# Optimization experiments

Hardware: AMD Instinct MI355X
Metric: run time of the kernel (lower is better)

## Reference

```python
import math
import jax, jax.numpy as jnp
from jax import lax
import numpy as np

D_MODEL = 1024
BATCH = 32
SEQ = 2048
DEPTH = 2

HEAD_DIM = 64
NSA_HEADS = 4
DIFF_HEADS = 4
FOX_HEADS = 8
NSA_WIDTH = NSA_HEADS * HEAD_DIM
DIFF_WIDTH = DIFF_HEADS * HEAD_DIM
FOX_WIDTH = FOX_HEADS * HEAD_DIM
MIX_WIDTH = NSA_WIDTH + DIFF_WIDTH + FOX_WIDTH
NSA_KV_HEADS = 1
NSA_GROUP = NSA_HEADS // NSA_KV_HEADS
NSA_BRANCHES = 3
CMP_BLOCK = 32
CMP_STRIDE = 16
CMP_HIDDEN = 256
SLC_BLOCK = 64
SLC_TOPK = 16
WINDOW = 512
DIFF_QK_DIM = HEAD_DIM // 2
DIFF_V_DIM = HEAD_DIM
D_FF = 2752
PLE_DIM = 256
ROPE_THETA = 10000.0
QUERY_BLOCK = 128
SLC_QUERY_BLOCK = 32
LN_EPS = 1e-5
NEG_BIG = -1e30
DEEPNORM_ALPHA = (2.0 * DEPTH) ** 0.25
DEEPNORM_BETA = (8.0 * DEPTH) ** -0.25
IN_SPLITS = (
    NSA_WIDTH,
    6 * NSA_KV_HEADS * HEAD_DIM,
    NSA_BRANCHES * NSA_HEADS,
    2 * DIFF_HEADS * DIFF_QK_DIM,
    2 * DIFF_HEADS * DIFF_QK_DIM,
    DIFF_HEADS * DIFF_V_DIM,
    FOX_WIDTH, FOX_WIDTH, FOX_WIDTH,
    FOX_HEADS,
)
IN_COLS = sum(IN_SPLITS)


def layer_norm(x, g, b):
    xf = x.astype(jnp.float32)
    mu = jnp.mean(xf, axis=-1, keepdims=True)
    var = jnp.mean(jnp.square(xf - mu), axis=-1, keepdims=True)
    return ((xf - mu) * lax.rsqrt(var + LN_EPS) * g.astype(jnp.float32) + b.astype(jnp.float32)).astype(x.dtype)


def rope(x, pos):
    d = x.shape[-1]
    inv = ROPE_THETA ** (-jnp.arange(0, d, 2, dtype=jnp.float32) / d)
    ang = pos.astype(jnp.float32)[:, None] * inv[None, :]
    cos = jnp.cos(ang)[:, None, :]
    sin = jnp.sin(ang)[:, None, :]
    xf = x.astype(jnp.float32)
    x1, x2 = xf[..., : d // 2], xf[..., d // 2:]
    return jnp.concatenate([x1 * cos - x2 * sin, x2 * cos + x1 * sin], axis=-1).astype(x.dtype)


def swiglu(x, w_gate, w_up, w_down):
    return (jax.nn.silu(x @ w_gate) * (x @ w_up)) @ w_down


def masked_softmax(s, mask):
    p = jax.nn.softmax(jnp.where(mask, s.astype(jnp.float32), NEG_BIG), axis=-1)
    return jnp.where(mask, p, 0.0)


def sweep(fn, n_blocks):
    out = jnp.moveaxis(lax.map(fn, jnp.arange(n_blocks)), 0, 1)
    return out.reshape((out.shape[0], -1) + out.shape[3:])


def cmp_to_slc_matrix(n_cmp, n_slc):
    c0 = np.arange(n_cmp) * CMP_STRIDE
    s0 = np.arange(n_slc) * SLC_BLOCK
    m = (c0[:, None] < s0[None, :] + SLC_BLOCK) & (c0[:, None] + CMP_BLOCK > s0[None, :])
    return jnp.asarray(m.astype(np.float32))


def nsa_attention(q, k_cmp, v_cmp, k_slc, v_slc, k_win, v_win, gates, pos_k, pos_v, phi_k1, phi_k2, phi_v1, phi_v2):
    B, S = q.shape[0], q.shape[1]
    scale = HEAD_DIM ** -0.5
    t = jnp.arange(S)
    n_cmp = (S - CMP_BLOCK) // CMP_STRIDE + 1
    starts = jnp.arange(n_cmp) * CMP_STRIDE
    idx = starts[:, None] + jnp.arange(CMP_BLOCK)[None, :]

    def compress(kv, pe, w1, w2):
        blk = kv[:, idx] + pe[:, None, :]
        blk = jnp.transpose(blk, (0, 1, 3, 2, 4)).reshape(B, n_cmp, NSA_KV_HEADS, CMP_BLOCK * HEAD_DIM)
        return jax.nn.gelu(blk @ w1) @ w2

    block_end = starts + CMP_BLOCK - 1
    kc = rope(compress(k_cmp, pos_k, phi_k1, phi_k2), block_end)
    vc = compress(v_cmp, pos_v, phi_v1, phi_v2)
    mask_c = block_end[None, :] <= t[:, None]
    s_c = jnp.einsum('bthgd,bchd->bhgtc', q, kc) * scale
    p_c = masked_softmax(s_c, mask_c)
    o_cmp = jnp.einsum('bhgtc,bchd->bthgd', p_c.astype(vc.dtype), vc)
    n_slc = S // SLC_BLOCK
    top = min(SLC_TOPK, n_slc)
    imp = jnp.sum(p_c, axis=2) @ cmp_to_slc_matrix(n_cmp, n_slc)
    j = jnp.arange(n_slc)[None, :]
    blk_t = (t // SLC_BLOCK)[:, None]
    forced = (j == 0) | (j == blk_t) | (j == blk_t - 1)
    valid = j * SLC_BLOCK <= t[:, None]
    score = jnp.where(forced, 1e9, jnp.where(valid, imp, -1.0))
    _, sel = lax.top_k(score, top)
    sel = jnp.transpose(sel, (0, 2, 1, 3))
    k_blk = jnp.transpose(k_slc.reshape(B, n_slc, SLC_BLOCK, NSA_KV_HEADS, HEAD_DIM), (0, 3, 1, 2, 4))
    v_blk = jnp.transpose(v_slc.reshape(B, n_slc, SLC_BLOCK, NSA_KV_HEADS, HEAD_DIM), (0, 3, 1, 2, 4))
    b_idx = jnp.arange(B)[:, None, None, None]
    h_idx = jnp.arange(NSA_KV_HEADS)[None, None, :, None]

    def slc_block(i):
        t0 = i * SLC_QUERY_BLOCK
        qb = lax.dynamic_slice_in_dim(q, t0, SLC_QUERY_BLOCK, axis=1)
        sb = lax.dynamic_slice_in_dim(sel, t0, SLC_QUERY_BLOCK, axis=1)
        kg = k_blk[b_idx, h_idx, sb]
        vg = v_blk[b_idx, h_idx, sb].reshape(B, SLC_QUERY_BLOCK, NSA_KV_HEADS, top * SLC_BLOCK, HEAD_DIM)
        key_pos = sb[..., None] * SLC_BLOCK + jnp.arange(SLC_BLOCK)
        tq = t0 + jnp.arange(SLC_QUERY_BLOCK)
        mask = (key_pos <= tq[None, :, None, None, None]).reshape(B, SLC_QUERY_BLOCK, NSA_KV_HEADS, 1, top * SLC_BLOCK)
        s = jnp.einsum('bqhgd,bqhkld->bqhgkl', qb, kg) * scale
        p = masked_softmax(s.reshape(B, SLC_QUERY_BLOCK, NSA_KV_HEADS, NSA_GROUP, top * SLC_BLOCK), mask)
        return jnp.einsum('bqhgn,bqhnd->bqhgd', p.astype(vg.dtype), vg)

    o_slc = sweep(slc_block, S // SLC_QUERY_BLOCK)
    k_pad = jnp.pad(k_win, ((0, 0), (WINDOW, 0), (0, 0), (0, 0)))
    v_pad = jnp.pad(v_win, ((0, 0), (WINDOW, 0), (0, 0), (0, 0)))

    def win_block(i):
        t0 = i * QUERY_BLOCK
        qb = lax.dynamic_slice_in_dim(q, t0, QUERY_BLOCK, axis=1)
        kb = lax.dynamic_slice_in_dim(k_pad, t0, WINDOW + QUERY_BLOCK, axis=1)
        vb = lax.dynamic_slice_in_dim(v_pad, t0, WINDOW + QUERY_BLOCK, axis=1)
        key_pos = t0 - WINDOW + jnp.arange(WINDOW + QUERY_BLOCK)
        tq = (t0 + jnp.arange(QUERY_BLOCK))[:, None]
        mask = (key_pos[None, :] <= tq) & (key_pos[None, :] > tq - WINDOW) & (key_pos[None, :] >= 0)
        s = jnp.einsum('bqhgd,bkhd->bhgqk', qb, kb) * scale
        p = masked_softmax(s, mask)
        return jnp.einsum('bhgqk,bkhd->bqhgd', p.astype(vb.dtype), vb)

    o_win = sweep(win_block, S // QUERY_BLOCK)
    out = gates[..., 0:1] * o_cmp + gates[..., 1:2] * o_slc + gates[..., 2:3] * o_win
    return out.reshape(B, S, NSA_WIDTH)


def diff_attention(q, k, v, lam_params, subln_g, lambda_init):
    B, S = q.shape[0], q.shape[1]
    lp = lam_params.astype(jnp.float32)
    lam = jnp.exp(jnp.sum(lp[0] * lp[1])) - jnp.exp(jnp.sum(lp[2] * lp[3])) + lambda_init
    scale = DIFF_QK_DIM ** -0.5
    kpos = jnp.arange(S)

    def block(i):
        t0 = i * QUERY_BLOCK
        qb = lax.dynamic_slice_in_dim(q, t0, QUERY_BLOCK, axis=1)
        mask = kpos[None, :] <= (t0 + jnp.arange(QUERY_BLOCK))[:, None]
        s = jnp.einsum('bqhcd,bkhcd->bhcqk', qb, k) * scale
        p = masked_softmax(s, mask)
        a = p[:, :, 0] - lam * p[:, :, 1]
        return jnp.einsum('bhqk,bkhd->bqhd', a.astype(v.dtype), v)

    o = sweep(block, S // QUERY_BLOCK).astype(jnp.float32)
    o = o * lax.rsqrt(jnp.mean(jnp.square(o), axis=-1, keepdims=True) + LN_EPS) * subln_g.astype(jnp.float32)
    o = o * (1.0 - lambda_init)
    return o.astype(v.dtype).reshape(B, S, DIFF_WIDTH)


def forgetting_attention(q, k, v, f_logit):
    B, S = q.shape[0], q.shape[1]
    c = jnp.cumsum(jax.nn.log_sigmoid(f_logit.astype(jnp.float32)), axis=1)
    cT = jnp.transpose(c, (0, 2, 1))
    scale = HEAD_DIM ** -0.5
    kpos = jnp.arange(S)

    def block(i):
        t0 = i * QUERY_BLOCK
        qb = lax.dynamic_slice_in_dim(q, t0, QUERY_BLOCK, axis=1)
        cq = lax.dynamic_slice_in_dim(cT, t0, QUERY_BLOCK, axis=2)
        mask = kpos[None, :] <= (t0 + jnp.arange(QUERY_BLOCK))[:, None]
        s = jnp.einsum('bqhd,bkhd->bhqk', qb, k).astype(jnp.float32) * scale + (cq[..., :, None] - cT[..., None, :])
        p = masked_softmax(s, mask)
        return jnp.einsum('bhqk,bkhd->bqhd', p.astype(v.dtype), v)

    return sweep(block, S // QUERY_BLOCK).reshape(B, S, FOX_WIDTH)


def hybrid_mixer(x, w_in, fox_b_f, nsa_pos_k, nsa_pos_v, nsa_phi_k1, nsa_phi_k2, nsa_phi_v1, nsa_phi_v2,
                 diff_lambda, diff_subln_g, w_out, lambda_init):
    B, S, _ = x.shape
    pos = jnp.arange(S, dtype=jnp.int32)
    proj = x @ w_in
    offsets = np.cumsum(IN_SPLITS)[:-1].tolist()
    nsa_q, nsa_kv, nsa_g, diff_q, diff_k, diff_v, fox_q, fox_k, fox_v, fox_f = jnp.split(proj, offsets, axis=-1)
    q = rope(nsa_q.reshape(B, S, NSA_HEADS, HEAD_DIM), pos).reshape(B, S, NSA_KV_HEADS, NSA_GROUP, HEAD_DIM)
    kv = nsa_kv.reshape(B, S, 6, NSA_KV_HEADS, HEAD_DIM)
    gates = jax.nn.sigmoid(nsa_g.reshape(B, S, NSA_KV_HEADS, NSA_GROUP, NSA_BRANCHES))
    o_nsa = nsa_attention(q, kv[:, :, 0], kv[:, :, 1], rope(kv[:, :, 2], pos), kv[:, :, 3],
                          rope(kv[:, :, 4], pos), kv[:, :, 5], gates,
                          nsa_pos_k, nsa_pos_v, nsa_phi_k1, nsa_phi_k2, nsa_phi_v1, nsa_phi_v2)
    dq = rope(diff_q.reshape(B, S, 2 * DIFF_HEADS, DIFF_QK_DIM), pos).reshape(B, S, DIFF_HEADS, 2, DIFF_QK_DIM)
    dk = rope(diff_k.reshape(B, S, 2 * DIFF_HEADS, DIFF_QK_DIM), pos).reshape(B, S, DIFF_HEADS, 2, DIFF_QK_DIM)
    o_diff = diff_attention(dq, dk, diff_v.reshape(B, S, DIFF_HEADS, DIFF_V_DIM), diff_lambda, diff_subln_g, lambda_init)
    o_fox = forgetting_attention(fox_q.reshape(B, S, FOX_HEADS, HEAD_DIM), fox_k.reshape(B, S, FOX_HEADS, HEAD_DIM),
                                 fox_v.reshape(B, S, FOX_HEADS, HEAD_DIM), fox_f + fox_b_f)
    return jnp.concatenate([o_nsa, o_diff, o_fox], axis=-1) @ w_out


def setup_inputs(seed: int = 0) -> dict:
    key = jax.random.key(seed)
    ks = iter(jax.random.split(key, 32))
    L = DEPTH
# ... rest of the reference not shown
```

## Files before the change

kernel.hip:

```cpp
#include <hip/hip_runtime.h>
#include <hip/hip_cooperative_groups.h>
#include <cstdio>
#include <cstdint>
#include <cmath>
namespace cg = cooperative_groups;

namespace pg8 {
#define PG8_LAS __attribute__((address_space(3)))
typedef unsigned short bf16_t;
typedef short bf16x8 __attribute__((ext_vector_type(8)));
typedef float f32x4 __attribute__((ext_vector_type(4)));
typedef unsigned u32x4 __attribute__((ext_vector_type(4)));
constexpr int BM = 256, BK = 64, HALF = 128, HTB = HALF * BK * 2  , STAGE_BYTES = 8 * HTB, NXCD = 8, WGM = 8;

__host__ __device__ __forceinline__ int lds_byte(int r, int c) { const int st = (r >> 4) * 2 + (c >> 5), rr = r & 15, cc = c & 31, ob = rr * 64 + cc * 2; return st * 1024 + (ob ^ (((ob >> 9) & 1) << 5)); }
__host__ __device__ __forceinline__ void stage_rc(int b, int& R, int& C) { const int st = b / 1024, sb = b % 1024, swz = sb ^ (((sb >> 9) & 1) << 5); R = (st >> 1) * 16 + swz / 64; C = (st & 1) * 32 + (swz % 64) / 2; }
__host__ __device__ __forceinline__ int perm32(int rho) { const int n = rho >> 4, i = rho & 15; return 8 * (i >> 2) + 4 * n + (i & 3); }

struct Unit { int pm, pn; };
struct Gemm { const bf16_t* A; const bf16_t* Bt; int M, N, K; };

struct StaticOrder {
    int nM, nN, nwg, G, c;
    __host__ __device__ void init(int M, int N, int G_, int c_) { nM = M / BM; nN = N / BM; nwg = nM * nN; G = G_; c = c_; }
    __host__ __device__ bool next(int i, Unit& u) const {
        const long L = (long)i * G + c; if (L >= nwg) return false;
        int wgid = (int)L; { const int q = nwg / NXCD, r = nwg % NXCD, xcd = wgid % NXCD, off = wgid / NXCD; wgid = (xcd < r ? xcd * (q + 1) : r * (q + 1) + (xcd - r) * q) + off; }
        const int nig = WGM * nN, gid = wgid / nig, fm = gid * WGM, gsz = (nM - fm) < WGM ? (nM - fm) : WGM;
        u.pm = fm + ((wgid % nig) % gsz); u.pn = (wgid % nig) / gsz; return true;
    }
    __device__ __forceinline__ void a_ready(const Unit&) const {}
    __device__ __forceinline__ void done(const Unit&) const {}
};

__device__ __forceinline__ unsigned cvt_pk_bf16(float lo, float hi) { unsigned r; asm volatile("v_cvt_pk_bf16_f32 %0, %1, %2" : "=v"(r) : "v"(lo), "v"(hi)); return r; }
typedef unsigned u32x2 __attribute__((ext_vector_type(2)));
typedef float f32x2 __attribute__((ext_vector_type(2)));
struct EpiBf16 {
    static constexpr bool PERM = true, AFTER_DRAIN = false;
    bf16_t* O; int ldc;
    __device__ __forceinline__ void operator()(const f32x4 (&acc)[2][2][4][2], const Unit& u, int wr, int wc, int fr, int fq) const {
        const int row0 = u.pm * BM + wr * 64 + fr; const int col0 = u.pn * BM + wc * 32 + 8 * fq;
#pragma unroll
        for (int ai = 0; ai < 2; ++ai)
#pragma unroll
            for (int m = 0; m < 4; ++m) { bf16_t* rowp = O + (size_t)(row0 + ai * HALF + m * 16) * ldc + col0;
#pragma unroll
                for (int bj = 0; bj < 2; ++bj) { const f32x4 v0 = acc[ai][bj][m][0], v1 = acc[ai][bj][m][1];
                    u32x4 w; w.x = cvt_pk_bf16(v0[0], v0[1]); w.y = cvt_pk_bf16(v0[2], v0[3]); w.z = cvt_pk_bf16(v1[0], v1[1]); w.w = cvt_pk_bf16(v1[2], v1[3]);
                    *(u32x4*)(rowp + bj * HALF) = w; } __builtin_amdgcn_sched_barrier(0); }
    }
};
__device__ __forceinline__ float silu_mul(float g, float uu) { return g * uu * __builtin_amdgcn_rcpf(1.0f + __builtin_amdgcn_exp2f(-1.44269504f * g)); }
struct EpiSwiGLU {
    static constexpr bool PERM = true, AFTER_DRAIN = false;
    bf16_t* H; int ldh;
    __device__ __forceinline__ void operator()(const f32x4 (&acc)[2][2][4][2], const Unit& u, int wr, int wc, int fr, int fq) const {
        const int row0 = u.pm * BM + wr * 64 + fr; const int col0 = u.pn * HALF + wc * 32 + 8 * fq;
#pragma unroll
        for (int ai = 0; ai < 2; ++ai)
#pragma unroll
            for (int m = 0; m < 4; ++m) { bf16_t* rowp = H + (size_t)(row0 + ai * HALF + m * 16) * ldh + col0;
                const f32x4 g0 = acc[ai][0][m][0], g1 = acc[ai][0][m][1], u0 = acc[ai][1][m][0], u1 = acc[ai][1][m][1];
                u32x4 w; w.x = cvt_pk_bf16(silu_mul(g0[0], u0[0]), silu_mul(g0[1], u0[1])); w.y = cvt_pk_bf16(silu_mul(g0[2], u0[2]), silu_mul(g0[3], u0[3]));
                w.z = cvt_pk_bf16(silu_mul(g1[0], u1[0]), silu_mul(g1[1], u1[1])); w.w = cvt_pk_bf16(silu_mul(g1[2], u1[2]), silu_mul(g1[3], u1[3]));
                *(u32x4*)rowp = w; __builtin_amdgcn_sched_barrier(0); }
    }
};
struct EpiResid {
    static constexpr bool PERM = false, AFTER_DRAIN = false;
    const float* X; float* Y; float alpha, s; const float* ST; const float* g; const float* b;
    __device__ __forceinline__ void operator()(const f32x4 (&acc)[2][2][4][2], const Unit& u, int wr, int wc, int fr, int fq) const {
        const int col0 = u.pn * BM + wc * 32 + 4 * fq;
#pragma unroll
        for (int ai = 0; ai < 2; ++ai)
#pragma unroll
            for (int m = 0; m < 4; ++m) { const int row = u.pm * BM + ai * HALF + wr * 64 + m * 16 + fr; const size_t off = (size_t)row * 1024 + col0;
                f32x2 st = {0.f, 1.f}; if (ST) st = *(const f32x2*)(ST + 2 * (size_t)row);
#pragma unroll
                for (int bj = 0; bj < 2; ++bj)
#pragma unroll
                    for (int n = 0; n < 2; ++n) { f32x4 xv = *(const f32x4*)(X + off + bj * HALF + n * 16);
                        if (ST) { const f32x4 gv = *(const f32x4*)(g + col0 + bj * HALF + n * 16), bv = *(const f32x4*)(b + col0 + bj * HALF + n * 16); xv = (xv - st[0]) * st[1] * gv + bv; }
                        *(f32x4*)(Y + off + bj * HALF + n * 16) = xv * alpha + acc[ai][bj][m][n] * s; } }
    }
};
struct EpiPle {
    static constexpr bool PERM = false, AFTER_DRAIN = false;
    const float* X; float* OUT; bf16_t* XB; const float* bias; const bf16_t* PP; const float* ST; const float* g; const float* b;
    __device__ __forceinline__ void operator()(const f32x4 (&acc)[2][2][4][2], const Unit& u, int wr, int wc, int fr, int fq) const {
        const int col0 = u.pn * BM + wc * 32 + 4 * fq;
#pragma unroll
        for (int ai = 0; ai < 2; ++ai)
#pragma unroll
            for (int m = 0; m < 4; ++m) { const int row = u.pm * BM + ai * HALF + wr * 64 + m * 16 + fr; const size_t off = (size_t)row * 1024 + col0;
                const f32x2 st = *(const f32x2*)(ST + 2 * (size_t)row);
#pragma unroll
                for (int bj = 0; bj < 2; ++bj)
#pragma unroll
                    for (int n = 0; n < 2; ++n) { const int co = bj * HALF + n * 16;
                        f32x4 xv = *(const f32x4*)(X + off + co); const f32x4 bv = *(const f32x4*)(bias + col0 + co);
                        { const f32x4 gv = *(const f32x4*)(g + col0 + co), lb = *(const f32x4*)(b + col0 + co); xv = (xv - st[0]) * st[1] * gv + lb; }
                        const u32x2 pw = *(const u32x2*)(PP + off + co);
                        f32x4 pv; pv[0] = __uint_as_float(pw.x << 16); pv[1] = __uint_as_float(pw.x & 0xffff0000u); pv[2] = __uint_as_float(pw.y << 16); pv[3] = __uint_as_float(pw.y & 0xffff0000u);
                        f32x4 o;
#pragma unroll
                        for (int e = 0; e < 4; ++e) { const float z = acc[ai][bj][m][n][e] + bv[e]; const float sg = __builtin_amdgcn_rcpf(1.0f + __builtin_amdgcn_exp2f(-1.44269504f * z)); o[e] = xv[e] + sg * pv[e]; }
                        *(f32x4*)(OUT + off + co) = o;
                        u32x2 w; w.x = cvt_pk_bf16(o[0], o[1]); w.y = cvt_pk_bf16(o[2], o[3]); *(u32x2*)(XB + off + co) = w; } }
    }
};
template <class Epi, class Sched, bool ALIGN_EPI = false, bool SP2 = false>
__device__ __forceinline__ void gemm_phase(PG8_LAS unsigned char* lds, const Gemm g, const Sched& S, const Epi& E, const int tid_in) {
    int tid_ = tid_in; asm volatile("" : "+v"(tid_));
    const int tid = tid_, wid = __builtin_amdgcn_readfirstlane(tid >> 6), lane = tid & 63, wr = wid >> 2, wc = wid & 3, fr = lane & 15, fq = lane >> 4;
    const int K = g.K, nt = K / BK;
    unsigned voffA[2], voffB[2];
#pragma unroll
    for (int i = 0; i < 2; ++i) { int R, C; stage_rc(tid * 16 + i * 8192, R, C); const int Rb = Epi::PERM ? ((R & ~31) + perm32(R & 31)) : R;
        voffA[i] = (unsigned)(R * K + C) * 2u; voffB[i] = (unsigned)(Rb * K + C) * 2u; }
    const size_t kstep = (size_t)(BK * 2);
    const size_t hstep = (size_t)HALF * K * 2;
    const size_t tstep = 2 * hstep;
    const unsigned ldsw = (unsigned)wid * 1024u;
    const int aoff = lds_byte(wr * 64 + fr, fq * 8), boff = lds_byte(wc * 32 + fr, fq * 8);
#define PG8_SA(b, h) (((b) * 2 + (h)) * HTB)
#define PG8_SB(b, h) ((4 + (b) * 2 + (h)) * HTB)
#define PG8_STAGE(bufoff, gbase, voff) do { _Pragma("unroll") for (int _i = 0; _i < 2; ++_i) \
        __builtin_amdgcn_global_load_lds((const unsigned*)((const char*)(gbase) + (voff)[_i]), (PG8_LAS unsigned*)(lds + (bufoff) + ldsw + _i * 8192), 16, 0, 0); } while (0)
#define PG8_LDA(dst, b, h) do { _Pragma("unroll") for (int m = 0; m < 4; ++m) _Pragma("unroll") for (int k = 0; k < 2; ++k) dst[m][k] = *(const PG8_LAS bf16x8*)(lds + PG8_SA(b, h) + aoff + m * 2048 + k * 1024); } while (0)
#define PG8_LDB(dst, b, h) do { _Pragma("unroll") for (int n = 0; n < 2; ++n) _Pragma("unroll") for (int k = 0; k < 2; ++k) dst[n][k] = *(const PG8_LAS bf16x8*)(lds + PG8_SB(b, h) + boff + n * 2048 + k * 1024); } while (0)
#define PG8_MMA(ai, bj, At, Bt) do { __builtin_amdgcn_s_setprio(1); _Pragma("unroll") for (int m = 0; m < 4; ++m) _Pragma("unroll") for (int n = 0; n < 2; ++n) _Pragma("unroll") for (int k = 0; k < 2; ++k) \
        acc[ai][bj][m][n] = __builtin_amdgcn_mfma_f32_16x16x32_bf16(Bt[n][k], At[m][k], acc[ai][bj][m][n], 0, 0, 0); __builtin_amdgcn_s_setprio(0); } while (0)
#define PG8_WAIT_V(n) asm volatile("s_waitcnt vmcnt(" #n ")" ::: "memory")
#define PG8_WAIT_L(n) asm volatile("s_waitcnt lgkmcnt(" #n ")" ::: "memory")
#define PG8_BAR __builtin_amdgcn_s_barrier()
#define PG8_SCHED __builtin_amdgcn_sched_barrier(0)
    Unit cur, nxt; int ui = 0;
    if (!S.next(0, cur)) return;
    f32x4 acc[2][2][4][2];
#pragma unroll
    for (int a = 0; a < 2; ++a)
// ... 93 lines not shown
typedef short s16x4 __attribute__((ext_vector_type(4)));
typedef float f32x2 __attribute__((ext_vector_type(2)));
typedef float f32x4 __attribute__((ext_vector_type(4)));
typedef float f32x16 __attribute__((ext_vector_type(16)));
typedef unsigned u32x2 __attribute__((ext_vector_type(2)));
typedef unsigned u32x4 __attribute__((ext_vector_type(4)));
typedef __bf16 bf16x2_t __attribute__((ext_vector_type(2)));

constexpr int DM = 1024, BATCH = 32, SEQ = 2048, DEPTH = 2, MTOK = BATCH * SEQ, DFF = 2752, DFFP = 2816, NUP = 2 * DFFP, NPROJ = 3072, PLED = 256;
constexpr int IN_COLS = 2964;
constexpr int C_NQ = 0, C_NKV = 256, C_DQ = 640, C_DK = 896, C_DV = 1152, C_FQ = 1408, C_FK = 1920, C_FV = 2432, C_NG = 2944, C_FF = 2956;
constexpr float LN_EPS = 1e-5f;
constexpr float DN_ALPHA = 1.41421356237f;
constexpr float LOG2E = 1.44269504089f;

constexpr size_t MiB = 1u << 20;
constexpr size_t WS_CTL = 0;
constexpr size_t WS_TBL = 1 * MiB;
constexpr size_t TB_COS64 = 0, TB_SIN64 = 256 * 1024, TB_COS32 = 512 * 1024, TB_SIN32 = 640 * 1024, TB_CBIAS = 768 * 1024, TB_LAM = 772 * 1024;
constexpr size_t WS_KC = 2 * MiB, WS_VC = 2 * MiB + 512 * 1024;
constexpr size_t WS_SEL = 3 * MiB;
constexpr size_t WS_CKL = 4 * MiB;
constexpr size_t WS_W = 8 * MiB, W_LAYER = 46 * MiB;
constexpr size_t W_UP1 = 0, W_DN1 = 11 * MiB, W_UP2 = W_DN1 + 5632 * 1024, W_DN2 = W_UP2 + 11 * MiB, W_IN = W_DN2 + 5632 * 1024, W_OUT = W_IN + 6 * MiB,
                 W_PLEG = W_OUT + 2 * MiB, W_PLEP = W_PLEG + 2 * MiB, W_K1 = W_PLEP + 512 * 1024, W_V1 = W_K1 + 1 * MiB, W_K2 = W_V1 + 1 * MiB, W_V2 = W_K2 + 32 * 1024;
static_assert(W_V2 + 32 * 1024 <= W_LAYER, "weights fit");
constexpr size_t WS_XB = 100 * MiB;
constexpr size_t WS_PB = 228 * MiB;
constexpr size_t WS_OCMP = 292 * MiB;
constexpr size_t WS_MIX = 356 * MiB;
constexpr size_t WS_BIG = 484 * MiB;
constexpr size_t WS_END = 868 * MiB;
constexpr size_t WS_LNST = 6 * MiB;
constexpr int CW_QUEUE = 64;

DI unsigned pk2(float lo, float hi) { f32x2 v = {lo, hi}; return __builtin_bit_cast(unsigned, __builtin_convertvector(v, bf16x2_t)); }
DI float bf2f(bf16_t h) { return __uint_as_float((unsigned)h << 16); }
DI bf16_t f2bf(float f) { return (bf16_t)(pk2(f, 0.f) & 0xffffu); }
DI float wave_sum(float v) {
#pragma unroll
    for (int o = 1; o < 64; o <<= 1) v += __shfl_xor(v, o);
    return v;
}
DI int crow(int i, int hh) { return (i & 3) + 8 * (i >> 2) + 4 * hh; }
#define MFMA32(a, b, c) __builtin_amdgcn_mfma_f32_32x32x16_bf16((a), (b), (c), 0, 0, 0)
#define MFMA16(a, b, c) __builtin_amdgcn_mfma_f32_16x16x32_bf16((a), (b), (c), 0, 0, 0)
#define LDS_WAIT() asm volatile("s_waitcnt lgkmcnt(0)" ::: "memory")

struct Args {
    const float* in[24]; float* out; unsigned char* ws; int ph_lo, ph_hi;
};
typedef const __attribute__((address_space(4))) Args* ARGP;
struct Ctx {
    int tid, lane, wave, bid, G;
    unsigned char* ws; LAS unsigned char* lds;
};

DI void tr_item(const float* W, int ldn, int Ksrc, int srccol, bf16_t* WT, int ldk, int k0, int nrow0, LAS float* scr, int lane) {
#pragma unroll
    for (int i = 0; i < 32; ++i) { const int kk = 2 * i + (lane >> 5), k = k0 + kk; float v = 0.f; if (srccol >= 0 && k < Ksrc) v = W[(size_t)k * ldn + srccol]; scr[kk * 33 + (lane & 31)] = v; }
    LDS_WAIT();
    const int c = lane & 7;
#pragma unroll
    for (int j = 0; j < 4; ++j) { const int n = (lane >> 3) + 8 * j; const LAS float* s = scr + (8 * c) * 33 + n;
        u32x4 o; o.x = pk2(s[0 * 33], s[1 * 33]); o.y = pk2(s[2 * 33], s[3 * 33]); o.z = pk2(s[4 * 33], s[5 * 33]); o.w = pk2(s[6 * 33], s[7 * 33]);
        *(u32x4*)(WT + (size_t)(nrow0 + n) * ldk + k0 + 8 * c) = o; }
    LDS_WAIT();
}
DI int win_map(int n) { return n < 640 ? n : (n < 2944 ? n + 12 : (n < 2956 ? n - 2944 + 640 : (n < 2964 ? n : -1))); }

DI void prep_phase(const Ctx& C, ARGP a) {
    LAS float* scr = (LAS float*)(C.lds + C.wave * 16384);
    const int gw = C.bid * 8 + C.wave, NGW = C.G * 8, lane = C.lane;
    constexpr int I_UP = 16 * 176, I_DN = 44 * 32, I_IN = 16 * 96, I_SQ = 16 * 32, I_PP = 4 * 32, I_P1 = 32 * 8, I_P2 = 4 * 2;
    constexpr int PER_LAYER = 2 * I_UP + 2 * I_DN + I_IN + 2 * I_SQ + I_PP + 2 * I_P1 + 2 * I_P2;
    for (int it = gw; it < DEPTH * PER_LAYER; it += NGW) {
        const int L = it / PER_LAYER; int r = it % PER_LAYER;
        unsigned char* wb = C.ws + WS_W + (size_t)L * W_LAYER;
        if (r < 2 * I_UP) { const int f = r / I_UP; r %= I_UP; const int kb = r / 176, nb = r % 176; const int n = 32 * nb + (lane & 31);
            const int pn = n >> 8, bj = (n >> 7) & 1, hid = 128 * pn + (n & 127);
            const float* src = a->in[(f ? 7 : 4) + bj] + (size_t)L * DM * DFF;
            tr_item(src, DFF, DM, hid < DFF ? hid : -1, (bf16_t*)(wb + (f ? W_UP2 : W_UP1)), DM, 64 * kb, 32 * nb, scr, lane); continue; }
        r -= 2 * I_UP;
        if (r < 2 * I_DN) { const int f = r / I_DN; r %= I_DN; const int kb = r / 32, nb = r % 32;
            const float* src = a->in[f ? 9 : 6] + (size_t)L * DFF * DM;
            tr_item(src, DM, DFF, 32 * nb + (lane & 31), (bf16_t*)(wb + (f ? W_DN2 : W_DN1)), DFFP, 64 * kb, 32 * nb, scr, lane); continue; }
        r -= 2 * I_DN;
        if (r < I_IN) { const int kb = r / 96, nb = r % 96;
            tr_item(a->in[10] + (size_t)L * DM * IN_COLS, IN_COLS, DM, win_map(32 * nb + (lane & 31)), (bf16_t*)(wb + W_IN), DM, 64 * kb, 32 * nb, scr, lane); continue; }
        r -= I_IN;
        if (r < 2 * I_SQ) { const int f = r / I_SQ; r %= I_SQ; const int kb = r / 32, nb = r % 32;
            tr_item(a->in[f ? 21 : 20] + (size_t)L * DM * DM, DM, DM, 32 * nb + (lane & 31), (bf16_t*)(wb + (f ? W_PLEG : W_OUT)), DM, 64 * kb, 32 * nb, scr, lane); continue; }
        r -= 2 * I_SQ;
        if (r < I_PP) { const int kb = r / 32, nb = r % 32;
            tr_item(a->in[23] + (size_t)L * PLED * DM, DM, PLED, 32 * nb + (lane & 31), (bf16_t*)(wb + W_PLEP), PLED, 64 * kb, 32 * nb, scr, lane); continue; }
        r -= I_PP;
        if (r < 2 * I_P1) { const int f = r / I_P1; r %= I_P1; const int kb = r / 8, nb = r % 8;
            tr_item(a->in[f ? 16 : 14] + (size_t)L * 2048 * 256, 256, 2048, 32 * nb + (lane & 31), (bf16_t*)(wb + (f ? W_V1 : W_K1)), 2048, 64 * kb, 32 * nb, scr, lane); continue; }
        r -= 2 * I_P1;
        { const int f = r / I_P2; r %= I_P2; const int kb = r / 2, nb = r % 2;
            tr_item(a->in[f ? 17 : 15] + (size_t)L * 256 * 64, 64, 256, 32 * nb + (lane & 31), (bf16_t*)(wb + (f ? W_V2 : W_K2)), 256, 64 * kb, 32 * nb, scr, lane); }
    }
    const size_t gt = (size_t)C.bid * 512 + C.tid, NT = (size_t)C.G * 512;
    { const float* x = a->in[0]; bf16_t* xb = (bf16_t*)(C.ws + WS_XB); const float* p = a->in[1]; bf16_t* pb = (bf16_t*)(C.ws + WS_PB);
      constexpr size_t NX = (size_t)MTOK * DM / 8, NP = (size_t)DEPTH * MTOK * PLED / 8;
      for (size_t i0 = gt; i0 < NX + NP; i0 += 4 * NT) { f32x4 v[4][2];
#pragma unroll
          for (int q = 0; q < 4; ++q) { size_t i = i0 + q * NT; if (i >= NX + NP) i = gt; const float* src = i < NX ? x + i * 8 : p + (i - NX) * 8; v[q][0] = *(const f32x4*)src; v[q][1] = *(const f32x4*)(src + 4); }
#pragma unroll
          for (int q = 0; q < 4; ++q) { size_t i = i0 + q * NT; if (i >= NX + NP) i = gt; bf16_t* dst = i < NX ? xb + i * 8 : pb + (i - NX) * 8;
              u32x4 o; o.x = pk2(v[q][0][0], v[q][0][1]); o.y = pk2(v[q][0][2], v[q][0][3]); o.z = pk2(v[q][1][0], v[q][1][1]); o.w = pk2(v[q][1][2], v[q][1][3]); *(u32x4*)dst = o; } } }
    { float* tb = (float*)(C.ws + WS_TBL);
      for (size_t i = gt; i < (size_t)SEQ * 48; i += NT) {
          int pos, k; float inv; const bool big = i < (size_t)SEQ * 32; size_t j;
          if (big) { j = i; pos = (int)(i >> 5); k = (int)(i & 31); inv = exp2f(-(float)k * (13.2877123795f / 32.0f)); }
          else { j = i - (size_t)SEQ * 32; pos = (int)(j >> 4); k = (int)(j & 15); inv = exp2f(-(float)k * (13.2877123795f / 16.0f)); }
          const float ang = (float)pos * inv; double rv = (double)ang * 0.15915494309189535; rv -= floor(rv); const float fr = (float)rv;
          const float cs = __builtin_amdgcn_cosf(fr), sn = __builtin_amdgcn_sinf(fr);
          if (big) { tb[TB_COS64 / 4 + j] = cs; tb[TB_SIN64 / 4 + j] = sn; } else { tb[TB_COS32 / 4 + j] = cs; tb[TB_SIN32 / 4 + j] = sn; } } }
    { float* cb = (float*)(C.ws + WS_TBL + TB_CBIAS);
      for (int o = gw; o < DEPTH * 2 * 256; o += NGW) { const int L = o >> 9, kv = (o >> 8) & 1, n = o & 255;
          const float* pe = a->in[kv ? 13 : 12] + (size_t)L * 2048; const float* w1 = a->in[kv ? 16 : 14] + (size_t)L * 2048 * 256;
// ... 120 lines not shown
        acc[0][0] = MFMA16(a0, b0, acc[0][0]); acc[0][1] = MFMA16(a0, b1, acc[0][1]); acc[1][0] = MFMA16(a1, b0, acc[1][0]); acc[1][1] = MFMA16(a1, b1, acc[1][1]); }
#pragma unroll
    for (int mi = 0; mi < 2; ++mi)
#pragma unroll
        for (int ni = 0; ni < 2; ++ni) { const int n = 32 * w + 16 * ni + row16; const float bs = bias[n];
#pragma unroll
            for (int j = 0; j < 4; ++j) Hs[(16 * mi + quad * 4 + j) * HP + n] = f2bf(gelu_tanh(acc[mi][ni][j] + bs)); }
    __syncthreads();
    { const int mt = w >> 2, nt = w & 3; f32x4 a2 = {0.f, 0.f, 0.f, 0.f};
#pragma unroll
      for (int ks = 0; ks < 8; ++ks) { const bf16x8 av = *(const LAS bf16x8*)(Hs + (16 * mt + row16) * HP + 32 * ks + quad * 8);
          const bf16x8 bv = *(const bf16x8*)(W2t + (size_t)(16 * nt + row16) * 256 + 32 * ks + quad * 8); a2 = MFMA16(av, bv, a2); }
#pragma unroll
      for (int j = 0; j < 4; ++j) Os[(16 * mt + quad * 4 + j) * 64 + 16 * nt + row16] = a2[j]; }
    __syncthreads();
    { const int c = tid >> 4, cglob = 32 * cgp + c; bf16_t* op = outp + (size_t)(b * 128 + cglob) * 64;
#pragma unroll
      for (int e = 0; e < 2; ++e) { const int i = (tid & 15) * 2 + e; float x1 = Os[c * 64 + i], x2 = Os[c * 64 + i + 32];
          if (cglob >= 127) { x1 = 0.f; x2 = 0.f; }
          else if (kv == 0) { const int pos = 16 * cglob + 31; const float cs = cos64[pos * 32 + i], sn = sin64[pos * 32 + i]; const float y1 = x1 * cs - x2 * sn, y2 = x2 * cs + x1 * sn; x1 = y1; x2 = y2; }
          op[i] = f2bf(x1); op[i + 32] = f2bf(x2); } }
    __syncthreads();
}

DI void attn_prep_phase(const Ctx& C, ARGP a, int L) {
    bf16_t* proj = (bf16_t*)(C.ws + WS_BIG);
    const float* tb = (const float*)(C.ws + WS_TBL);
    const float* cos64 = tb + TB_COS64 / 4; const float* sin64 = tb + TB_SIN64 / 4; const float* cos32 = tb + TB_COS32 / 4; const float* sin32 = tb + TB_SIN32 / 4;
    unsigned char* wb = C.ws + WS_W + (size_t)L * W_LAYER;
    for (int u = C.bid; u < BATCH * 4 * 2; u += C.G) { const int kv = u & 1, cgp = (u >> 1) & 3, b = u >> 3;
        cmp_mlp_unit(C, proj, b, cgp, kv, (const bf16_t*)(wb + (kv ? W_V1 : W_K1)), (const bf16_t*)(wb + (kv ? W_V2 : W_K2)),
                     (const float*)(C.ws + WS_TBL + TB_CBIAS) + (L * 2 + kv) * 256, (bf16_t*)(C.ws + (kv ? WS_VC : WS_KC)), cos64, sin64); }
    const int gw = C.bid * 8 + C.wave, NGW = C.G * 8, lane = C.lane;
    for (int m = gw; m < MTOK; m += NGW) { const int pos = m & (SEQ - 1); bf16_t* row = proj + (size_t)m * NPROJ;
#pragma unroll
        for (int k = 0; k < 7; ++k) { const int pi = lane + 64 * k; int c0, half; float cs, sn;
            if (pi < 192) { int i; if (pi < 128) { c0 = C_NQ + (pi >> 5) * 64; i = pi & 31; } else if (pi < 160) { c0 = C_NKV + 128; i = pi - 128; } else { c0 = C_NKV + 256; i = pi - 160; }
                c0 += i; half = 32; cs = cos64[pos * 32 + i]; sn = sin64[pos * 32 + i]; }
            else { const int q = pi - 192; const int s = (q >> 4) & 7, i = q & 15; c0 = (q < 128 ? C_DQ : C_DK) + 32 * s + i; half = 16; cs = cos32[pos * 16 + i]; sn = sin32[pos * 16 + i]; }
            const float x1 = bf2f(row[c0]), x2 = bf2f(row[c0 + half]);
            row[c0] = f2bf(x1 * cs - x2 * sn); row[c0 + half] = f2bf(x2 * cs + x1 * sn); } }
    for (int u = gw; u < BATCH * 8; u += NGW) { const int b = u >> 3, h = u & 7; const float bf = a->in[11][L * 8 + h];
        float* ck = (float*)(C.ws + WS_CKL) + (size_t)u * SEQ + lane * 32; const bf16_t* fp = proj + (size_t)(b * SEQ + lane * 32) * NPROJ + C_FF + h;
        float run = 0.f; float loc[32];
#pragma unroll
        for (int i = 0; i < 32; ++i) { const float x = bf2f(fp[(size_t)i * NPROJ]) + bf; const float ls = fminf(x, 0.f) - log1pf(expf(-fabsf(x))); run += ls; loc[i] = run; }
        float incl = run;
#pragma unroll
        for (int o = 1; o < 64; o <<= 1) { const float t = __shfl_up(incl, o); if (lane >= o) incl += t; }
        const float base = incl - run;
#pragma unroll
        for (int i = 0; i < 32; ++i) ck[i] = (base + loc[i]) * LOG2E; }
}

constexpr int KP = 72;
DI void cmp_attn_phase(const Ctx& C, int L) {
    const bf16_t* proj = (const bf16_t*)(C.ws + WS_BIG);
    LAS bf16_t* Ks = (LAS bf16_t*)C.lds;
    LAS bf16_t* Vs = (LAS bf16_t*)(C.lds + 128 * KP * 2);
    LAS float* Ps = (LAS float*)(C.lds + 2 * 128 * KP * 2 + C.wave * 5120);
    LAS float* Sc = Ps + 8 * 128;
    const int tid = C.tid, lane = C.lane, w = C.wave, r = lane & 31, hh = lane >> 5;
    const float c1 = 0.125f * LOG2E;
    for (int ug = C.bid; ug < BATCH * 8; ug += C.G) {
        const int b = ug >> 3;
        __syncthreads();
        for (int idx = tid; idx < 128 * 8 * 2; idx += 512) { const int kvs = idx >> 10, rem = idx & 1023, c = rem >> 3, ch = rem & 7;
            const u32x4 v = *(const u32x4*)((const bf16_t*)(C.ws + (kvs ? WS_VC : WS_KC)) + (size_t)(b * 128 + c) * 64 + ch * 8);
            *(LAS u32x4*)((kvs ? Vs : Ks) + c * KP + ch * 8) = v; }
        __syncthreads();
        for (int uu = 0; uu < 4; ++uu) {
            const int t0 = ((ug & 7) * 4 + uu) * 64; const int tok = t0 + 8 * w + (r >> 2), g = r & 3; const size_t m = (size_t)b * SEQ + tok;
            bf16x8 qf[4];
#pragma unroll
// ... 276 lines not shown
            for (int s = 0; s < 4; ++s) qf[0][s] = *(const bf16x8*)(proj + mrow * NPROJ + C_NQ + g * 64 + 16 * s + 8 * hh);
            const unsigned sel = ((const unsigned*)(C.ws + WS_SEL))[mrow];
            const bf16_t* pb = proj + (size_t)b * SEQ * NPROJ + C_NKV;
            f32x16 o[1][2], keep[2]; float m[1] = {-1e30f}, l[1] = {0.f};
#pragma unroll
            for (int dt = 0; dt < 2; ++dt)
#pragma unroll
                for (int i = 0; i < 16; ++i) o[0][dt][i] = 0.f;
            flash_pass<false, true, 4, 1>(C, pb + 128, pb + 192, nullptr, 0, qb, qb, -1, qf, o, m, l, 0.125f * LOG2E, tok, sel, hh);
            { const float g1 = 1.0f / (1.0f + __expf(-bf2f(proj[mrow * NPROJ + C_NG + g * 3 + 1]))); const float inv = g1 / (l[0] + __shfl_xor(l[0], 32));
              const float* oc = (const float*)(C.ws + WS_OCMP) + mrow * 256 + g * 64;
#pragma unroll
              for (int dt = 0; dt < 2; ++dt)
#pragma unroll
                  for (int g4 = 0; g4 < 4; ++g4) { const f32x4 cv = *(const f32x4*)(oc + 32 * dt + 8 * g4 + 4 * hh);
#pragma unroll
                      for (int e = 0; e < 4; ++e) { keep[dt][4 * g4 + e] = o[0][dt][4 * g4 + e] * inv + cv[e]; o[0][dt][4 * g4 + e] = 0.f; } } }
            m[0] = -1e30f; l[0] = 0.f;
            const int jlo = qb >= 8 ? qb - 8 : 0;
            flash_pass<false, false, 4, 1>(C, pb + 256, pb + 320, nullptr, jlo, qb, qb, qb >= 8 ? qb - 8 : -1, qf, o, m, l, 0.125f * LOG2E, tok, 0xffffffffu, hh);
            { const float g2 = 1.0f / (1.0f + __expf(-bf2f(proj[mrow * NPROJ + C_NG + g * 3 + 2]))); const float inv = g2 / (l[0] + __shfl_xor(l[0], 32));
#pragma unroll
              for (int dt = 0; dt < 2; ++dt)
#pragma unroll
                  for (int i = 0; i < 16; ++i) keep[dt][i] += o[0][dt][i] * inv; }
            store_row64(mix + mrow * DM + g * 64, keep, hh);
        }
    }
}
constexpr int LDS_BYTES = 147456;
constexpr int N_PHASES = 1 + 13 * DEPTH;

template <class Epi>
DI void run_gemm(const Ctx& C, const bf16_t* A, const bf16_t* Bt, int N, int K, const Epi& E) {
    pg8::Gemm g{A, Bt, MTOK, N, K}; pg8::StaticOrder S; S.init(MTOK, N, C.G, C.bid);
    pg8::gemm_phase<Epi, pg8::StaticOrder, true, true>((LAS unsigned char*)C.lds, g, S, E, C.tid);
}

__global__ void __launch_bounds__(512, 2) mega_fwd(Args args_k) {
    const ARGP ap0 = (ARGP)__builtin_amdgcn_kernarg_segment_ptr();
    extern __shared__ __attribute__((aligned(16))) unsigned char lds_raw[];
    Ctx C; const int wave_s = __builtin_amdgcn_readfirstlane((int)threadIdx.x >> 6); C.wave = wave_s; C.lane = 0; C.tid = 0; C.bid = blockIdx.x; C.G = gridDim.x;
    C.ws = args_k.ws; C.lds = (LAS unsigned char*)lds_raw;
    cg::grid_group grid = cg::this_grid();
#define BST ((volatile LAS unsigned*)(C.lds + 131072 + 256))
    if (threadIdx.x < 2) BST[threadIdx.x] = 0u;
    __syncthreads();
    (void)xcd_barrier_post((unsigned*)(C.ws + WS_CTL) + 4096, BST);
    const int lo = args_k.ph_lo, hi = args_k.ph_hi;
    float* X = args_k.out;
    bf16_t* XB = (bf16_t*)(C.ws + WS_XB); bf16_t* BIG = (bf16_t*)(C.ws + WS_BIG); bf16_t* MIX = (bf16_t*)(C.ws + WS_MIX);
#define PH_BEGIN(k) if (lo <= (k) && (k) < hi) { ARGP args = ap0; asm volatile("" : "+s"(args)); { int l_ = (int)__builtin_amdgcn_mbcnt_hi(~0u, __builtin_amdgcn_mbcnt_lo(~0u, 0u)); asm volatile("" : "+v"(l_)); C.lane = l_; C.tid = wave_s * 64 + l_; }
#define PH_END(k) asm volatile("s_waitcnt vmcnt(0)" ::: "memory"); if ((k) + 1 < hi) { if ((k) == 0) grid.sync(); else { XcdBarrier xb_; xb_.bar = (unsigned*)(C.ws + WS_CTL) + 4096; xb_.x = xb_xcc_id(); xb_.st = BST; xcd_barrier(xb_); } } }
    PH_BEGIN(0) prep_phase(C, args); PH_END(0)
    for (int L = 0; L < DEPTH; ++L) {
        const int pb = 1 + 13 * L;
        unsigned char* wb = C.ws + WS_W + (size_t)L * W_LAYER;
        PH_BEGIN(pb + 0) { pg8::EpiSwiGLU E{BIG, DFFP}; run_gemm(C, L == 0 ? XB : MIX, (const bf16_t*)(wb + W_UP1), NUP, DM, E); } PH_END(pb + 0)
        PH_BEGIN(pb + 1) { pg8::EpiResid E{L == 0 ? args->in[0] : X, X, DN_ALPHA, 0.5f, nullptr, nullptr, nullptr}; run_gemm(C, BIG, (const bf16_t*)(wb + W_DN1), DM, DFFP, E); } PH_END(pb + 1)
        PH_BEGIN(pb + 2) ln_phase(C, X, XB, args->in[2] + (size_t)(L * 3 + 0) * DM, args->in[3] + (size_t)(L * 3 + 0) * DM); PH_END(pb + 2)
        PH_BEGIN(pb + 3) { pg8::EpiBf16 E{BIG, NPROJ}; run_gemm(C, XB, (const bf16_t*)(wb + W_IN), NPROJ, DM, E); } PH_END(pb + 3)
        PH_BEGIN(pb + 4) attn_prep_phase(C, args, L); PH_END(pb + 4)
        PH_BEGIN(pb + 5) cmp_attn_phase(C, L); PH_END(pb + 5)
        PH_BEGIN(pb + 6) attn_phase(C, args, L); PH_END(pb + 6)
        PH_BEGIN(pb + 7) { pg8::EpiResid E{X, X, DN_ALPHA, 1.0f, (const float*)(C.ws + WS_LNST), args->in[2] + (size_t)(L * 3 + 0) * DM, args->in[3] + (size_t)(L * 3 + 0) * DM}; run_gemm(C, MIX, (const bf16_t*)(wb + W_OUT), DM, DM, E); } PH_END(pb + 7)
        PH_BEGIN(pb + 8) ln_phase(C, X, XB, args->in[2] + (size_t)(L * 3 + 1) * DM, args->in[3] + (size_t)(L * 3 + 1) * DM); PH_END(pb + 8)
        PH_BEGIN(pb + 9) { pg8::EpiSwiGLU E{BIG, DFFP}; run_gemm(C, XB, (const bf16_t*)(wb + W_UP2), NUP, DM, E); } PH_END(pb + 9)
        PH_BEGIN(pb + 10) { pg8::EpiResid E{X, X, DN_ALPHA, 0.5f, (const float*)(C.ws + WS_LNST), args->in[2] + (size_t)(L * 3 + 1) * DM, args->in[3] + (size_t)(L * 3 + 1) * DM}; run_gemm(C, BIG, (const bf16_t*)(wb + W_DN2), DM, DFFP, E); } PH_END(pb + 10)
        PH_BEGIN(pb + 11) { ln_phase(C, X, XB, args->in[2] + (size_t)(L * 3 + 2) * DM, args->in[3] + (size_t)(L * 3 + 2) * DM); __syncthreads();
            pg8::EpiBf16 E{BIG, DM}; run_gemm(C, (const bf16_t*)(C.ws + WS_PB) + (size_t)L * MTOK * PLED, (const bf16_t*)(wb + W_PLEP), DM, PLED, E); } PH_END(pb + 11)
        PH_BEGIN(pb + 12) { pg8::EpiPle E{X, X, MIX, args->in[22] + (size_t)L * DM, BIG, (const float*)(C.ws + WS_LNST), args->in[2] + (size_t)(L * 3 + 2) * DM, args->in[3] + (size_t)(L * 3 + 2) * DM}; run_gemm(C, XB, (const bf16_t*)(wb + W_PLEG), DM, DM, E); } PH_END(pb + 12)
    }
}

#ifndef MK_SPLIT
#define MK_SPLIT 0
#endif
extern "C" void kernel_launch(void* const* d_in, const int* in_sizes, int n_in, void* d_out, int out_size, void* d_ws, size_t ws_size, hipStream_t stream) {
    static int grid = 0;
    if (grid == 0) {
        if (n_in != 24 || out_size != MTOK * DM || ws_size < WS_END) { fprintf(stderr, "kernel_launch: unexpected shapes (n_in %d out %d ws %zu)\n", n_in, out_size, ws_size); grid = -1; return; }
        if (hipFuncSetAttribute((const void*)mega_fwd, hipFuncAttributeMaxDynamicSharedMemorySize, LDS_BYTES) != hipSuccess) { fprintf(stderr, "kernel_launch: hipFuncSetAttribute failed\n"); grid = -1; return; }
        int dev = 0, cus = 0, per_cu = 0; hipGetDevice(&dev); hipDeviceGetAttribute(&cus, hipDeviceAttributeMultiprocessorCount, dev);
        hipOccupancyMaxActiveBlocksPerMultiprocessor(&per_cu, (const void*)mega_fwd, 512, LDS_BYTES);
        if (per_cu < 1) { fprintf(stderr, "kernel_launch: occupancy query says %d blocks/CU\n", per_cu); per_cu = 1; }
        (void)hipGetLastError();
        grid = cus;
    }
    if (grid < 0) return;
    hipMemsetAsync((char*)d_ws + WS_CTL, 0, 1 * MiB, stream);
    Args a{};
    for (int i = 0; i < 24; ++i) a.in[i] = (const float*)d_in[i];
    a.out = (float*)d_out; a.ws = (unsigned char*)d_ws;
#if MK_SPLIT
    for (int p = 0; p < N_PHASES; ++p) { a.ph_lo = p; a.ph_hi = p + 1; hipLaunchKernelGGL(mega_fwd, dim3(grid), dim3(512), LDS_BYTES, stream, a); }
#else
    a.ph_lo = 0; a.ph_hi = N_PHASES;
    void* kargs[] = {&a};
    hipError_t e = hipLaunchCooperativeKernel((const void*)mega_fwd, dim3(grid), dim3(512), kargs, LDS_BYTES, stream);
    if (e != hipSuccess) fprintf(stderr, "cooperative launch failed: %s (grid %d)\n", hipGetErrorString(e), grid);
#endif
}
```

Measured before the change: 8.875 ms.

## Fuse RoPE into input projection GEMM epilogue via permuted weight columns

The input-projection weight columns are permuted during prep so that each rotary pair (x1, x2) lands in the same accumulator lanes of the GEMM tile. RoPE is then applied in the GEMM epilogue before the bf16 store. This removes the separate in-place RoPE pass over the projection buffer in attn_prep, which was a strided read-modify-write. The change also skips the bf16 copy of the residual in the last layer's PLE epilogue, because nothing reads it, and adds an opaque-operand hint to one GEMM call. The cost is a more complex epilogue with extra table loads and a permuted column layout that must stay consistent with downstream consumers.

Result: no change. 8.765 ms (-1.2%).

```diff
diff --git a/kernel.hip b/kernel.hip
--- a/kernel.hip
+++ b/kernel.hip
@@ -4,6 +4,8 @@
 #include <cstdint>
 #include <cmath>
 namespace cg = cooperative_groups;
+
+constexpr size_t K_WS_BIG = (size_t)484 << 20, K_WS_TBL = (size_t)1 << 20, K_TB_COS64 = 0, K_TB_SIN64 = 256 * 1024, K_TB_COS32 = 512 * 1024, K_TB_SIN32 = 640 * 1024;
 
 namespace pg8 {
 #define PG8_LAS __attribute__((address_space(3)))
@@ -51,6 +53,34 @@
                     *(u32x4*)(rowp + bj * HALF) = w; } __builtin_amdgcn_sched_barrier(0); }
     }
 };
+__device__ __forceinline__ int proj_seg_type(int s) { return (s < 4 || s == 6 || s == 8) ? 1 : ((s >= 10 && s < 18) ? 2 : 0); }
+struct EpiProjRope {
+    static constexpr bool PERM = true, AFTER_DRAIN = false;
+    unsigned char* ws; int ldc;
+    __device__ __forceinline__ void operator()(const f32x4 (&acc)[2][2][4][2], const Unit& u, int wr, int wc, int fr, int fq) const {
+        asm volatile("" : "+v"(fr), "+v"(fq));
+        unsigned char* w_ = ws; asm volatile("" : "+s"(w_));
+        bf16_t* O = (bf16_t*)(w_ + ::K_WS_BIG); const float* cos64 = (const float*)(w_ + ::K_WS_TBL + ::K_TB_COS64); const float* sin64 = (const float*)(w_ + ::K_WS_TBL + ::K_TB_SIN64);
+        const float* cos32 = (const float*)(w_ + ::K_WS_TBL + ::K_TB_COS32); const float* sin32 = (const float*)(w_ + ::K_WS_TBL + ::K_TB_SIN32);
+        const int s = u.pn * 4 + wc, ty = proj_seg_type(s);
+        const int row0 = u.pm * BM + wr * 64 + fr;
+        const int d0 = (ty == 2) ? 64 * s + 32 * (fq >> 1) + 8 * (fq & 1) : 64 * s + 8 * fq;
+        const int dstep = (ty == 2) ? 16 : 32;
+        const float* ct = (ty == 2) ? cos32 : cos64; const float* st = (ty == 2) ? sin32 : sin64;
+        const int tw = (ty == 2) ? 16 : 32, i0 = (ty == 2) ? 8 * (fq & 1) : 8 * fq;
+#pragma unroll
+        for (int ai = 0; ai < 2; ++ai)
+#pragma unroll
+            for (int m = 0; m < 4; ++m) { const int row = row0 + ai * HALF + m * 16; bf16_t* rowp = O + (size_t)row * ldc + d0; const int pos = row & 2047;
+#pragma unroll
+                for (int n = 0; n < 2; ++n) { f32x4 x1 = acc[ai][0][m][n], x2 = acc[ai][1][m][n];
+                    if (ty != 0) { const f32x4 cv = *(const f32x4*)(ct + pos * tw + i0 + 4 * n), sv = *(const f32x4*)(st + pos * tw + i0 + 4 * n);
+                        const f32x4 y1 = x1 * cv - x2 * sv, y2 = x2 * cv + x1 * sv; x1 = y1; x2 = y2; }
+                    u32x2 w; w.x = cvt_pk_bf16(x1[0], x1[1]); w.y = cvt_pk_bf16(x1[2], x1[3]); *(u32x2*)(rowp + 4 * n) = w;
+                    w.x = cvt_pk_bf16(x2[0], x2[1]); w.y = cvt_pk_bf16(x2[2], x2[3]); *(u32x2*)(rowp + dstep + 4 * n) = w;
+                    __builtin_amdgcn_sched_barrier(0); } }
+    }
+};
 __device__ __forceinline__ float silu_mul(float g, float uu) { return g * uu * __builtin_amdgcn_rcpf(1.0f + __builtin_amdgcn_exp2f(-1.44269504f * g)); }
 struct EpiSwiGLU {
     static constexpr bool PERM = true, AFTER_DRAIN = false;
@@ -107,7 +137,7 @@
 #pragma unroll
                         for (int e = 0; e < 4; ++e) { const float z = acc[ai][bj][m][n][e] + bv[e]; const float sg = __builtin_amdgcn_rcpf(1.0f + __builtin_amdgcn_exp2f(-1.44269504f * z)); o[e] = xv[e] + sg * pv[e]; }
                         *(f32x4*)(OUT + off + co) = o;
-                        u32x2 w; w.x = cvt_pk_bf16(o[0], o[1]); w.y = cvt_pk_bf16(o[2], o[3]); *(u32x2*)(XB + off + co) = w; } }
+                        if (XB) { u32x2 w; w.x = cvt_pk_bf16(o[0], o[1]); w.y = cvt_pk_bf16(o[2], o[3]); *(u32x2*)(XB + off + co) = w; } } }
     }
 };
 template <class Epi, class Sched, bool ALIGN_EPI = false, bool SP2 = false>
@@ -267,6 +297,7 @@
 constexpr size_t WS_BIG = 484 * MiB;
 constexpr size_t WS_END = 868 * MiB;
 constexpr size_t WS_LNST = 6 * MiB;
+static_assert(K_WS_BIG == WS_BIG && K_WS_TBL == WS_TBL && K_TB_COS64 == TB_COS64 && K_TB_SIN64 == TB_SIN64 && K_TB_COS32 == TB_COS32 && K_TB_SIN32 == TB_SIN32, "epilogue offsets");
 constexpr int CW_QUEUE = 64;
 
 DI unsigned pk2(float lo, float hi) { f32x2 v = {lo, hi}; return __builtin_bit_cast(unsigned, __builtin_convertvector(v, bf16x2_t)); }
@@ -302,6 +333,8 @@
         *(u32x4*)(WT + (size_t)(nrow0 + n) * ldk + k0 + 8 * c) = o; }
     LDS_WAIT();
 }
+DI int proj_col_of_row(int n) { const int tile = n >> 8, bj = (n >> 7) & 1, wc = (n >> 5) & 3, j = n & 31, sg = tile * 4 + wc;
+    return (sg >= 10 && sg < 18) ? 64 * sg + 32 * (j >> 4) + 16 * bj + (j & 15) : 64 * sg + 32 * bj + j; }
 DI int win_map(int n) { return n < 640 ? n : (n < 2944 ? n + 12 : (n < 2956 ? n - 2944 + 640 : (n < 2964 ? n : -1))); }
 
 DI void prep_phase(const Ctx& C, ARGP a) {
@@ -322,7 +355,7 @@
             tr_item(src, DM, DFF, 32 * nb + (lane & 31), (bf16_t*)(wb + (f ? W_DN2 : W_DN1)), DFFP, 64 * kb, 32 * nb, scr, lane); continue; }
         r -= 2 * I_DN;
         if (r < I_IN) { const int kb = r / 96, nb = r % 96;
-            tr_item(a->in[10] + (size_t)L * DM * IN_COLS, IN_COLS, DM, win_map(32 * nb + (lane & 31)), (bf16_t*)(wb + W_IN), DM, 64 * kb, 32 * nb, scr, lane); continue; }
+            tr_item(a->in[10] + (size_t)L * DM * IN_COLS, IN_COLS, DM, win_map(proj_col_of_row(32 * nb + (lane & 31))), (bf16_t*)(wb + W_IN), DM, 64 * kb, 32 * nb, scr, lane); continue; }
         r -= I_IN;
         if (r < 2 * I_SQ) { const int f = r / I_SQ; r %= I_SQ; const int kb = r / 32, nb = r % 32;
             tr_item(a->in[f ? 21 : 20] + (size_t)L * DM * DM, DM, DM, 32 * nb + (lane & 31), (bf16_t*)(wb + (f ? W_PLEG : W_OUT)), DM, 64 * kb, 32 * nb, scr, lane); continue; }
@@ -509,14 +542,6 @@
         cmp_mlp_unit(C, proj, b, cgp, kv, (const bf16_t*)(wb + (kv ? W_V1 : W_K1)), (const bf16_t*)(wb + (kv ? W_V2 : W_K2)),
                      (const float*)(C.ws + WS_TBL + TB_CBIAS) + (L * 2 + kv) * 256, (bf16_t*)(C.ws + (kv ? WS_VC : WS_KC)), cos64, sin64); }
     const int gw = C.bid * 8 + C.wave, NGW = C.G * 8, lane = C.lane;
-    for (int m = gw; m < MTOK; m += NGW) { const int pos = m & (SEQ - 1); bf16_t* row = proj + (size_t)m * NPROJ;
-#pragma unroll
-        for (int k = 0; k < 7; ++k) { const int pi = lane + 64 * k; int c0, half; float cs, sn;
-            if (pi < 192) { int i; if (pi < 128) { c0 = C_NQ + (pi >> 5) * 64; i = pi & 31; } else if (pi < 160) { c0 = C_NKV + 128; i = pi - 128; } else { c0 = C_NKV + 256; i = pi - 160; }
-                c0 += i; half = 32; cs = cos64[pos * 32 + i]; sn = sin64[pos * 32 + i]; }
-            else { const int q = pi - 192; const int s = (q >> 4) & 7, i = q & 15; c0 = (q < 128 ? C_DQ : C_DK) + 32 * s + i; half = 16; cs = cos32[pos * 16 + i]; sn = sin32[pos * 16 + i]; }
-            const float x1 = bf2f(row[c0]), x2 = bf2f(row[c0 + half]);
-            row[c0] = f2bf(x1 * cs - x2 * sn); row[c0 + half] = f2bf(x2 * cs + x1 * sn); } }
     for (int u = gw; u < BATCH * 8; u += NGW) { const int b = u >> 3, h = u & 7; const float bf = a->in[11][L * 8 + h];
         float* ck = (float*)(C.ws + WS_CKL) + (size_t)u * SEQ + lane * 32; const bf16_t* fp = proj + (size_t)(b * SEQ + lane * 32) * NPROJ + C_FF + h;
         float run = 0.f; float loc[32];
@@ -859,7 +884,8 @@
 constexpr int N_PHASES = 1 + 13 * DEPTH;
 
 template <class Epi>
-DI void run_gemm(const Ctx& C, const bf16_t* A, const bf16_t* Bt, int N, int K, const Epi& E) {
+DI void run_gemm(const Ctx& C, const bf16_t* A, const bf16_t* Bt, int N, int K, const Epi& E, const bool opaque = false) {
+    if (opaque) asm volatile("" : "+s"(K), "+s"(N));
     pg8::Gemm g{A, Bt, MTOK, N, K}; pg8::StaticOrder S; S.init(MTOK, N, C.G, C.bid);
     pg8::gemm_phase<Epi, pg8::StaticOrder, true, true>((LAS unsigned char*)C.lds, g, S, E, C.tid);
 }
@@ -886,7 +912,7 @@
         PH_BEGIN(pb + 0) { pg8::EpiSwiGLU E{BIG, DFFP}; run_gemm(C, L == 0 ? XB : MIX, (const bf16_t*)(wb + W_UP1), NUP, DM, E); } PH_END(pb + 0)
         PH_BEGIN(pb + 1) { pg8::EpiResid E{L == 0 ? args->in[0] : X, X, DN_ALPHA, 0.5f, nullptr, nullptr, nullptr}; run_gemm(C, BIG, (const bf16_t*)(wb + W_DN1), DM, DFFP, E); } PH_END(pb + 1)
         PH_BEGIN(pb + 2) ln_phase(C, X, XB, args->in[2] + (size_t)(L * 3 + 0) * DM, args->in[3] + (size_t)(L * 3 + 0) * DM); PH_END(pb + 2)
-        PH_BEGIN(pb + 3) { pg8::EpiBf16 E{BIG, NPROJ}; run_gemm(C, XB, (const bf16_t*)(wb + W_IN), NPROJ, DM, E); } PH_END(pb + 3)
+        PH_BEGIN(pb + 3) { pg8::EpiProjRope E{C.ws, NPROJ}; run_gemm(C, XB, (const bf16_t*)(wb + W_IN), NPROJ, DM, E); } PH_END(pb + 3)
         PH_BEGIN(pb + 4) attn_prep_phase(C, args, L); PH_END(pb + 4)
         PH_BEGIN(pb + 5) cmp_attn_phase(C, L); PH_END(pb + 5)
         PH_BEGIN(pb + 6) attn_phase(C, args, L); PH_END(pb + 6)
@@ -895,8 +921,8 @@
         PH_BEGIN(pb + 9) { pg8::EpiSwiGLU E{BIG, DFFP}; run_gemm(C, XB, (const bf16_t*)(wb + W_UP2), NUP, DM, E); } PH_END(pb + 9)
         PH_BEGIN(pb + 10) { pg8::EpiResid E{X, X, DN_ALPHA, 0.5f, (const float*)(C.ws + WS_LNST), args->in[2] + (size_t)(L * 3 + 1) * DM, args->in[3] + (size_t)(L * 3 + 1) * DM}; run_gemm(C, BIG, (const bf16_t*)(wb + W_DN2), DM, DFFP, E); } PH_END(pb + 10)
         PH_BEGIN(pb + 11) { ln_phase(C, X, XB, args->in[2] + (size_t)(L * 3 + 2) * DM, args->in[3] + (size_t)(L * 3 + 2) * DM); __syncthreads();
-            pg8::EpiBf16 E{BIG, DM}; run_gemm(C, (const bf16_t*)(C.ws + WS_PB) + (size_t)L * MTOK * PLED, (const bf16_t*)(wb + W_PLEP), DM, PLED, E); } PH_END(pb + 11)
-        PH_BEGIN(pb + 12) { pg8::EpiPle E{X, X, MIX, args->in[22] + (size_t)L * DM, BIG, (const float*)(C.ws + WS_LNST), args->in[2] + (size_t)(L * 3 + 2) * DM, args->in[3] + (size_t)(L * 3 + 2) * DM}; run_gemm(C, XB, (const bf16_t*)(wb + W_PLEG), DM, DM, E); } PH_END(pb + 12)
+            pg8::EpiBf16 E{BIG, DM}; run_gemm(C, (const bf16_t*)(C.ws + WS_PB) + (size_t)L * MTOK * PLED, (const bf16_t*)(wb + W_PLEP), DM, PLED, E, true); } PH_END(pb + 11)
+        PH_BEGIN(pb + 12) { pg8::EpiPle E{X, X, L == DEPTH - 1 ? (bf16_t*)nullptr : MIX, args->in[22] + (size_t)L * DM, BIG, (const float*)(C.ws + WS_LNST), args->in[2] + (size_t)(L * 3 + 2) * DM, args->in[3] + (size_t)(L * 3 + 2) * DM}; run_gemm(C, XB, (const bf16_t*)(wb + W_PLEG), DM, DM, E); } PH_END(pb + 12)
     }
 }
 
```
